# Optimization experiments

Hardware: AMD Instinct MI355X
Metric: run time of the kernel (lower is better)

## Reference

```python
"""Two-layer interleaved hybrid decoder trunk (causal).

Layer i uses token mixer (i mod 2): 0 -> multi-scale retention (chunkwise recurrent form),
1 -> forgetting attention (softmax attention with cumulative log-forget-gate bias).
Every layer: macaron half-step SwiGLU, token mixer, macaron half-step SwiGLU, then a
Gemma-3n style gated per-layer input embedding. Pre-RMSNorm everywhere, one final RMSNorm.

Inputs:
  x            (BATCH, SEQ, D_MODEL)
  p            (DEPTH, BATCH, SEQ, D_PLE)
  norm_w       (DEPTH, 4, D_MODEL)           gains: ffn1, mixer, ffn2, per-layer-input gate
  ffn_w_in     (DEPTH, 2, D_MODEL, 2*D_FF)   [gate | up] for the two half FFNs
  ffn_w_out    (DEPTH, 2, D_FF, D_MODEL)
  ret_w_in     (N_RET, D_MODEL, RET_IN)      [q | k | v | g]
  ret_gn_w     (N_RET, RET_HEADS, RET_DV)
  ret_w_out    (N_RET, RET_HEADS*RET_DV, D_MODEL)
  fox_w_in     (N_FOX, D_MODEL, FOX_IN)      [q | k | v | forget logits]
  fox_b_f      (N_FOX, FOX_HEADS)
  fox_w_out    (N_FOX, D_MODEL, D_MODEL)
  ple_w_proj   (DEPTH, D_PLE, D_MODEL)
  ple_w_gate   (DEPTH, D_MODEL, D_MODEL)
  final_norm_w (D_MODEL,)
Output: (BATCH, SEQ, D_MODEL)
"""
import jax, jax.numpy as jnp
from jax import lax

D_MODEL = 1024
BATCH = 8
SEQ = 4096
DEPTH = 2

N_MIXERS = 2
N_RET = (DEPTH + 1) // 2
N_FOX = DEPTH // 2
D_PLE = 256
D_FF = 2816
EPS = 1e-6
RET_DK = 256
RET_HEADS = D_MODEL // RET_DK
RET_DV = 2 * RET_DK
RET_CHUNK = 128
ROPE_BASE = 10000.0
RET_IN = RET_HEADS * (2 * RET_DK + 2 * RET_DV)
FOX_DH = 64
FOX_HEADS = D_MODEL // FOX_DH
FOX_BLOCK = 128
FOX_IN = 3 * FOX_HEADS * FOX_DH + FOX_HEADS


def rmsnorm(x, w):
    xf = x.astype(jnp.float32)
    y = xf * lax.rsqrt(jnp.mean(xf * xf, axis=-1, keepdims=True) + EPS)
    return (y * w.astype(jnp.float32)).astype(x.dtype)


def swiglu(x, w_in, w_out):
    g, u = jnp.split(x @ w_in, 2, axis=-1)
    return (jax.nn.silu(g) * u) @ w_out


def rotary(x, pos):
    half = x.shape[-1] // 2
    inv_freq = ROPE_BASE ** (-jnp.arange(half, dtype=jnp.float32) / half)
    ang = pos[:, None] * inv_freq[None, :]
    cos = jnp.cos(ang)[None, :, None, :]
    sin = jnp.sin(ang)[None, :, None, :]
    xf = x.astype(jnp.float32)
    x1, x2 = xf[..., :half], xf[..., half:]
    return jnp.concatenate([x1 * cos - x2 * sin, x1 * sin + x2 * cos], axis=-1).astype(x.dtype)


def retention(h, w_in, gn_w, w_out):
    B, S, _ = h.shape
    H, DK, DV, C = RET_HEADS, RET_DK, RET_DV, RET_CHUNK
    NC = S // C
    q, k, v, g = jnp.split(h @ w_in, [H * DK, 2 * H * DK, 2 * H * DK + H * DV], axis=-1)
    pos = jnp.arange(S, dtype=jnp.float32)
    q = rotary(q.reshape(B, S, H, DK), pos)
    k = rotary(k.reshape(B, S, H, DK), pos) * (DK ** -0.5)
    v = v.reshape(B, S, H, DV)
    log_gamma = jnp.log1p(-jnp.exp2(-5.0 - jnp.arange(H, dtype=jnp.float32)))
    idx = jnp.arange(C, dtype=jnp.float32)
    diff = idx[:, None] - idx[None, :]
    decay_intra = jnp.where(diff[None] >= 0,
                            jnp.exp(log_gamma[:, None, None] * jnp.maximum(diff, 0.0)[None]), 0.0)
    zeta = jnp.exp(log_gamma[:, None] * (C - 1 - idx)[None, :])
    xi = jnp.exp(log_gamma[:, None] * (idx + 1)[None, :]).T
    gamma_c = jnp.exp(log_gamma * C)

    def to_chunks(t):
        return t.reshape(B, NC, C, H, t.shape[-1]).transpose(1, 0, 2, 3, 4)

    def step(state, inp):
        qc, kc, vc = inp
        qf, kf, vf = (t.astype(jnp.float32) for t in (qc, kc, vc))
        s = jnp.einsum('bqhd,bkhd->bhqk', qf, kf) * decay_intra[None]
        inner = jnp.einsum('bhqk,bkhe->bqhe', s, vf)
        cross = jnp.einsum('bqhd,bhde->bqhe', qf, state) * xi[None, :, :, None]
        new_state = gamma_c[None, :, None, None] * state + jnp.einsum('bkhd,hk,bkhe->bhde', kf, zeta, vf)
        return new_state, (inner + cross).astype(qc.dtype)

    state0 = jnp.zeros((B, H, DK, DV), jnp.float32)
    _, o = lax.scan(step, state0, (to_chunks(q), to_chunks(k), to_chunks(v)))
    o = o.transpose(1, 0, 2, 3, 4).reshape(B, S, H, DV)
    o = rmsnorm(o, gn_w)
    y = jax.nn.silu(g) * o.reshape(B, S, H * DV)
    return y @ w_out


def forgetting_attention(h, w_in, b_f, w_out):
    B, S, D = h.shape
    H, DH, Q = FOX_HEADS, FOX_DH, FOX_BLOCK
    NB = S // Q
    q, k, v, fz = jnp.split(h @ w_in, [H * DH, 2 * H * DH, 3 * H * DH], axis=-1)
    q = q.reshape(B, S, H, DH).transpose(0, 2, 1, 3)
    k = k.reshape(B, S, H, DH).transpose(0, 2, 1, 3)
    v = v.reshape(B, S, H, DH).transpose(0, 2, 1, 3)
    log_f = jax.nn.log_sigmoid(fz.astype(jnp.float32) + b_f.astype(jnp.float32))
    c = jnp.cumsum(log_f, axis=1).transpose(0, 2, 1)
    kpos = jnp.arange(S)
    scale = DH ** -0.5

    def block(i):
        start = i * Q
        qb = lax.dynamic_slice_in_dim(q, start, Q, axis=2)
        cb = lax.dynamic_slice_in_dim(c, start, Q, axis=2)
        logits = (jnp.einsum('bhqd,bhkd->bhqk', qb, k).astype(jnp.float32) * scale
                  + cb[..., None] - c[:, :, None, :])
        qpos = start + jnp.arange(Q)
        logits = jnp.where((kpos[None, :] <= qpos[:, None])[None, None], logits, -jnp.inf)
        w = jax.nn.softmax(logits, axis=-1)
        return jnp.einsum('bhqk,bhkd->bhqd', w.astype(v.dtype), v)

    o = lax.map(block, jnp.arange(NB))
    o = o.transpose(1, 0, 3, 2, 4).reshape(B, S, H * DH)
    return o @ w_out


def setup_inputs(seed: int = 0) -> dict:
    key = jax.random.key(seed)
    ks = jax.random.split(key, 14)
    f32 = jnp.float32
    nrm = lambda k, shape, fan: jax.random.normal(k, shape, f32) * (fan ** -0.5)
    return {
        "x": jax.random.normal(ks[0], (BATCH, SEQ, D_MODEL), f32),
        "p": jax.random.normal(ks[1], (DEPTH, BATCH, SEQ, D_PLE), f32),
        "norm_w": 1.0 + 0.02 * jax.random.normal(ks[2], (DEPTH, 4, D_MODEL), f32),
        "ffn_w_in": nrm(ks[3], (DEPTH, 2, D_MODEL, 2 * D_FF), D_MODEL),
        "ffn_w_out": nrm(ks[4], (DEPTH, 2, D_FF, D_MODEL), D_FF),
        "ret_w_in": nrm(ks[5], (N_RET, D_MODEL, RET_IN), D_MODEL),
        "ret_gn_w": 1.0 + 0.02 * jax.random.normal(ks[6], (N_RET, RET_HEADS, RET_DV), f32),
        "ret_w_out": nrm(ks[7], (N_RET, RET_HEADS * RET_DV, D_MODEL), RET_HEADS * RET_DV),
        "fox_w_in": nrm(ks[8], (N_FOX, D_MODEL, FOX_IN), D_MODEL),
        "fox_b_f": jax.random.uniform(ks[9], (N_FOX, FOX_HEADS), f32, 1.0, 4.0),
        "fox_w_out": nrm(ks[10], (N_FOX, D_MODEL, D_MODEL), D_MODEL),
        "ple_w_proj": nrm(ks[11], (DEPTH, D_PLE, D_MODEL), D_PLE),
        "ple_w_gate": nrm(ks[12], (DEPTH, D_MODEL, D_MODEL), D_MODEL),
        "final_norm_w": 1.0 + 0.02 * jax.random.normal(ks[13], (D_MODEL,), f32),
    }


def reference(x, p, norm_w, ffn_w_in, ffn_w_out, ret_w_in, ret_gn_w, ret_w_out,
              fox_w_in, fox_b_f, fox_w_out, ple_w_proj, ple_w_gate, final_norm_w):
    h = x
    for i in range(DEPTH):
        nw = norm_w[i]
        h = h + 0.5 * swiglu(rmsnorm(h, nw[0]), ffn_w_in[i, 0], ffn_w_out[i, 0])
        hn = rmsnorm(h, nw[1])
        j = i // N_MIXERS
        if i % N_MIXERS == 0:
            h = h + retention(hn, ret_w_in[j], ret_gn_w[j], ret_w_out[j])
        else:
            h = h + forgetting_attention(hn, fox_w_in[j], fox_b_f[j], fox_w_out[j])
        h = h + 0.5 * swiglu(rmsnorm(h, nw[2]), ffn_w_in[i, 1], ffn_w_out[i, 1])
        gate = jax.nn.sigmoid(rmsnorm(h, nw[3]) @ ple_w_gate[i])
        h = h + gate * (p[i] @ ple_w_proj[i])
    return rmsnorm(h, final_norm_w)
```

## Files before the change

kernel.hip:

```cpp
#include <hip/hip_runtime.h>
#include <hip/hip_cooperative_groups.h>
#include <cstdio>
#include <cstdint>
namespace cg = cooperative_groups;
#define GAS __attribute__((address_space(1)))
#define LAS __attribute__((address_space(3)))
namespace pg8 {
#define PG8_LAS __attribute__((address_space(3)))
typedef unsigned short bf16_t;
typedef short bf16x8 __attribute__((ext_vector_type(8)));
typedef float f32x4 __attribute__((ext_vector_type(4)));
typedef unsigned u32x4 __attribute__((ext_vector_type(4)));
constexpr int BM = 256, BK = 64, HALF = 128, HTB = HALF * BK * 2  , STAGE_BYTES = 8 * HTB, NXCD = 8, WGM = 8;

__host__ __device__ __forceinline__ int lds_byte(int r, int c) { const int st = (r >> 4) * 2 + (c >> 5), rr = r & 15, cc = c & 31, ob = rr * 64 + cc * 2; return st * 1024 + (ob ^ (((ob >> 9) & 1) << 5)); }
__host__ __device__ __forceinline__ void stage_rc(int b, int& R, int& C) { const int st = b / 1024, sb = b % 1024, swz = sb ^ (((sb >> 9) & 1) << 5); R = (st >> 1) * 16 + swz / 64; C = (st & 1) * 32 + (swz % 64) / 2; }
__host__ __device__ __forceinline__ int perm32(int rho) { const int n = rho >> 4, i = rho & 15; return 8 * (i >> 2) + 4 * n + (i & 3); }

struct Unit { int pm, pn; };
struct Gemm { const bf16_t* A; const bf16_t* Bt; int M, N, K; };

struct StaticOrder {
    int nM, nN, nwg, G, c;
    __host__ __device__ void init(int M, int N, int G_, int c_) { nM = M / BM; nN = N / BM; nwg = nM * nN; G = G_; c = c_; }
    __host__ __device__ bool next(int i, Unit& u) const {
        const long L = (long)i * G + c; if (L >= nwg) return false;
        int wgid = (int)L; { const int q = nwg / NXCD, r = nwg % NXCD, xcd = wgid % NXCD, off = wgid / NXCD; wgid = (xcd < r ? xcd * (q + 1) : r * (q + 1) + (xcd - r) * q) + off; }
        const int nig = WGM * nN, gid = wgid / nig, fm = gid * WGM, gsz = (nM - fm) < WGM ? (nM - fm) : WGM;
        u.pm = fm + ((wgid % nig) % gsz); u.pn = (wgid % nig) / gsz; return true;
    }
    __device__ __forceinline__ void a_ready(const Unit&) const {}
    __device__ __forceinline__ void done(const Unit&) const {}
};
__device__ __forceinline__ unsigned cvt_pk_bf16(float lo, float hi) { unsigned r; asm volatile("v_cvt_pk_bf16_f32 %0, %1, %2" : "=v"(r) : "v"(lo), "v"(hi)); return r; }
__device__ __forceinline__ u32x4 pack8(const f32x4 v0, const f32x4 v1) { u32x4 w; w.x = cvt_pk_bf16(v0[0], v0[1]); w.y = cvt_pk_bf16(v0[2], v0[3]); w.z = cvt_pk_bf16(v1[0], v1[1]); w.w = cvt_pk_bf16(v1[2], v1[3]); return w; }
__device__ __forceinline__ float bflo(unsigned u) { return __uint_as_float(u << 16); }
__device__ __forceinline__ float bfhi(unsigned u) { return __uint_as_float(u & 0xffff0000u); }
__device__ __forceinline__ void unpack8(const u32x4 w, f32x4& v0, f32x4& v1) { v0 = (f32x4){bflo(w.x), bfhi(w.x), bflo(w.y), bfhi(w.y)}; v1 = (f32x4){bflo(w.z), bfhi(w.z), bflo(w.w), bfhi(w.w)}; }
__device__ __forceinline__ float sigm(float x) { return __builtin_amdgcn_rcpf(1.0f + __builtin_amdgcn_exp2f(-1.4426950408889634f * x)); }
__device__ __forceinline__ f32x4 silu4(const f32x4 x) { return (f32x4){x[0] * sigm(x[0]), x[1] * sigm(x[1]), x[2] * sigm(x[2]), x[3] * sigm(x[3])}; }
__device__ __forceinline__ f32x4 sigm4(const f32x4 x) { return (f32x4){sigm(x[0]), sigm(x[1]), sigm(x[2]), sigm(x[3])}; }
__device__ __forceinline__ float sum16(const float* p) { const f32x4* q = (const f32x4*)p; const f32x4 a = q[0], b = q[1], c = q[2], d = q[3];
    return (((a[0] + a[1]) + (a[2] + a[3])) + ((b[0] + b[1]) + (b[2] + b[3]))) + (((c[0] + c[1]) + (c[2] + c[3])) + ((d[0] + d[1]) + (d[2] + d[3]))); }
__device__ __forceinline__ float rinv_of(const float* ss, int r) { return 1.0f / sqrtf(sum16(ss + (size_t)r * 16) * (1.0f / 1024.0f) + 1e-6f); }
#define EPI_ARGS const f32x4 (&acc)[2][2][4][2], const Unit& u, int wr, int wc, int fr, int fq
#define EPI_ROWS(ai, m) (u.pm * BM + (ai) * HALF + wr * 64 + (m) * 16 + fr)

struct EpiSwiglu { static constexpr bool PERM = true, AFTER_DRAIN = false; bf16_t* act; const float* ss;
    __device__ __forceinline__ void operator()(EPI_ARGS) const {
        const int col0 = u.pn * HALF + wc * 32 + 8 * fq;
#pragma unroll
        for (int ai = 0; ai < 2; ++ai)
#pragma unroll
            for (int m = 0; m < 4; ++m) { const int r = EPI_ROWS(ai, m); const float ri = rinv_of(ss, r);
                const f32x4 a0 = silu4(acc[ai][0][m][0] * ri) * (acc[ai][1][m][0] * ri), a1 = silu4(acc[ai][0][m][1] * ri) * (acc[ai][1][m][1] * ri);
                *(u32x4*)(act + (size_t)r * 2816 + col0) = pack8(a0, a1); }
    }
};
struct EpiRes { static constexpr bool PERM = true, AFTER_DRAIN = false; const bf16_t* rin; bf16_t* rout; float* ssn; float scale;
    __device__ __forceinline__ void operator()(EPI_ARGS) const {
#pragma unroll
        for (int ai = 0; ai < 2; ++ai)
#pragma unroll
            for (int m = 0; m < 4; ++m) { const int r = EPI_ROWS(ai, m); float sq = 0.f;
#pragma unroll
                for (int bj = 0; bj < 2; ++bj) { const size_t off = (size_t)r * 1024 + u.pn * BM + bj * HALF + wc * 32 + 8 * fq;
                    f32x4 h0, h1; unpack8(*(const u32x4*)(rin + off), h0, h1);
                    const f32x4 v0 = h0 + acc[ai][bj][m][0] * scale, v1 = h1 + acc[ai][bj][m][1] * scale;
                    *(u32x4*)(rout + off) = pack8(v0, v1);
                    sq += (v0[0] * v0[0] + v0[1] * v0[1]) + (v0[2] * v0[2] + v0[3] * v0[3]) + (v1[0] * v1[0] + v1[1] * v1[1]) + (v1[2] * v1[2] + v1[3] * v1[3]); }
                sq += __shfl_xor(sq, 16); sq += __shfl_xor(sq, 32); if (fq == 0) ssn[(size_t)r * 16 + u.pn * 4 + wc] = sq; }
    }
};
template <bool F32OUT> struct EpiPle { static constexpr bool PERM = true, AFTER_DRAIN = false; const bf16_t* rin; bf16_t* rout; float* fout; float* ssn; const float* ss; const bf16_t* pp;
    __device__ __forceinline__ void operator()(EPI_ARGS) const {
#pragma unroll
        for (int ai = 0; ai < 2; ++ai)
#pragma unroll
            for (int m = 0; m < 4; ++m) { const int r = EPI_ROWS(ai, m); const float ri = rinv_of(ss, r); float sq = 0.f;
#pragma unroll
                for (int bj = 0; bj < 2; ++bj) { const size_t off = (size_t)r * 1024 + u.pn * BM + bj * HALF + wc * 32 + 8 * fq;
                    f32x4 p0, p1, h0, h1; unpack8(*(const u32x4*)(pp + off), p0, p1); unpack8(*(const u32x4*)(rin + off), h0, h1);
                    const f32x4 v0 = h0 + sigm4(acc[ai][bj][m][0] * ri) * p0, v1 = h1 + sigm4(acc[ai][bj][m][1] * ri) * p1;
                    if (F32OUT) { *(f32x4*)(fout + off) = v0; *(f32x4*)(fout + off + 4) = v1; }
                    else { *(u32x4*)(rout + off) = pack8(v0, v1);
                        sq += (v0[0] * v0[0] + v0[1] * v0[1]) + (v0[2] * v0[2] + v0[3] * v0[3]) + (v1[0] * v1[0] + v1[1] * v1[1]) + (v1[2] * v1[2] + v1[3] * v1[3]); } }
                if (!F32OUT) { sq += __shfl_xor(sq, 16); sq += __shfl_xor(sq, 32); if (fq == 0) ssn[(size_t)r * 16 + u.pn * 4 + wc] = sq; } }
    }
};
struct EpiPlain { static constexpr bool PERM = true, AFTER_DRAIN = false; bf16_t* O; int ldc; const float* ss; int split_cols; size_t split_stride; float scale0;
    __device__ __forceinline__ void operator()(EPI_ARGS) const {
        int colt = u.pn * BM; bf16_t* base = O; float sc = 1.f;
        if (split_cols) { const int t = colt / split_cols; base += (size_t)t * split_stride; colt -= t * split_cols; if (t == 0) sc = scale0; }
        const int col0 = colt + wc * 32 + 8 * fq;
#pragma unroll
        for (int ai = 0; ai < 2; ++ai)
#pragma unroll
            for (int m = 0; m < 4; ++m) { const int r = EPI_ROWS(ai, m); const float ri = (ss ? rinv_of(ss, r) : 1.0f) * sc;
#pragma unroll
                for (int bj = 0; bj < 2; ++bj) *(u32x4*)(base + (size_t)r * ldc + col0 + bj * HALF) = pack8(acc[ai][bj][m][0] * ri, acc[ai][bj][m][1] * ri); }
    }
};
struct EpiRetIn { static constexpr bool PERM = true, AFTER_DRAIN = false; bf16_t* Qt; bf16_t* Kt; bf16_t* V; const float* ss; const float* rope  ;
    __device__ __forceinline__ void operator()(EPI_ARGS) const {
        const int pn = u.pn;
        if (pn >= 8) {
            const int col0 = (pn - 8) * BM + wc * 32 + 8 * fq;
#pragma unroll
            for (int ai = 0; ai < 2; ++ai)
#pragma unroll
                for (int m = 0; m < 4; ++m) { const int r = EPI_ROWS(ai, m); const float ri = rinv_of(ss, r);
#pragma unroll
                    for (int bj = 0; bj < 2; ++bj) *(u32x4*)(V + (size_t)r * 2048 + col0 + bj * HALF) = pack8(acc[ai][bj][m][0] * ri, acc[ai][bj][m][1] * ri); }
            return;
        }
        const bool isk = pn >= 4; const int hd = pn & 3; bf16_t* outp = isk ? Kt : Qt;
        const float lg = log2f(1.0f - exp2f(-5.0f - (float)hd));
// ... 414 lines not shown
};

__device__ __forceinline__ XcdBarrier xcd_barrier_post(unsigned* bar, volatile LAS unsigned* st) {
    XcdBarrier b; b.bar = bar; b.x = xb_xcc_id(); b.st = st;
    if (threadIdx.x == 0) (void)xb_add(&bar[XB_XCNT(b.x)], 1u);
    return b;
}
__device__ __forceinline__ void xcd_barrier_complete(unsigned* bar, unsigned x, unsigned& nloc, unsigned& nx) {
    const unsigned G = gridDim.x * gridDim.y * gridDim.z;
    unsigned sum, cnt, mine, sp = 0u;
    for (;;) {
        sum = 0u; cnt = 0u; mine = 0u;
#pragma unroll
        for (unsigned j = 0; j < 16; ++j) { const unsigned c = xb_ld(&bar[XB_XCNT(j)]); sum += c; cnt += (c > 0u) ? 1u : 0u; mine = (j == x) ? c : mine; }
        if (sum == G) break;
        __builtin_amdgcn_s_sleep(1);
        if ((++sp & 255u) == 0u) { if (xb_ld(&bar[XB_TMO])) break; if (sp > XB_SPIN_CAP) { atomicAdd(&bar[XB_TMO], 1u); break; } }
    }
    nloc = mine > 0u ? mine : 1u; nx = cnt > 0u ? cnt : 1u;
}

__device__ __forceinline__ void xcd_barrier(const XcdBarrier& b) {
    asm volatile("s_waitcnt vmcnt(0)" ::: "memory");
    __syncthreads();
    if (threadIdx.x == 0) {
        unsigned* bar = b.bar;
        __builtin_amdgcn_s_waitcnt(0);
        unsigned nloc = b.st[0], nx = b.st[1];
        if (nloc == 0u) { xcd_barrier_complete(bar, b.x, nloc, nx); b.st[0] = nloc; b.st[1] = nx; }
        const unsigned old = xb_add(&bar[XB_XSUB(b.x)], 1u);
        const unsigned gen = old / nloc;
        if (old + 1u == (gen + 1u) * nloc) {
            __builtin_amdgcn_fence(__ATOMIC_RELEASE, "agent");
            asm volatile("s_waitcnt vmcnt(0)" ::: "memory");
            const unsigned og = xb_add(&bar[XB_TOP], 1u);
            const unsigned tg = og / nx;
            if (og + 1u == (tg + 1u) * nx) xb_add(&bar[XB_TOPGEN], 1u);
            else XB_SPIN(xb_ld(&bar[XB_TOPGEN]) == tg, bar);
            __builtin_amdgcn_fence(__ATOMIC_ACQUIRE, "agent");
            xb_add(&bar[XB_XGEN(b.x)], 1u);
            asm volatile("s_waitcnt vmcnt(0)" ::: "memory");
        } else {
            XB_SPIN(xb_ld(&bar[XB_XGEN(b.x)]) == gen, bar);
            __builtin_amdgcn_fence(__ATOMIC_ACQUIRE, "agent");
            asm volatile("s_waitcnt vmcnt(0)" ::: "memory");
        }
    }
    __syncthreads();
}
constexpr int BATCH = 8, SEQ = 4096, DM = 1024, T = BATCH * SEQ, DFF = 2816, DPLE = 256;
constexpr int NWAVES = 8;
typedef unsigned short bf16;
typedef unsigned v4u __attribute__((ext_vector_type(4)));
typedef unsigned v2u __attribute__((ext_vector_type(2)));
typedef float f32x4 __attribute__((ext_vector_type(4)));
typedef short bf16x8 __attribute__((ext_vector_type(8)));
typedef short v4i16 __attribute__((ext_vector_type(4)));
__device__ __forceinline__ unsigned f2bf(float f) { unsigned u = __builtin_bit_cast(unsigned, f); return (u + 0x7fffu + ((u >> 16) & 1u)) >> 16; }
__device__ __forceinline__ unsigned pk2(float lo, float hi) { return f2bf(lo) | (f2bf(hi) << 16); }

constexpr size_t MiB = 1u << 20;
constexpr size_t WS_SS = 456 * MiB;
constexpr size_t WS_HSS = 474 * MiB;
constexpr size_t WS_BAR = 1856 * 1024;
constexpr size_t WS_LOGF = 2 * MiB;
constexpr size_t WS_ROPE = 4 * MiB;
constexpr size_t WS_WFFI = 8 * MiB;
constexpr size_t WS_WFFO = 52 * MiB;
constexpr size_t WS_WRIN = 74 * MiB;
constexpr size_t WS_WRG = 82 * MiB;
constexpr size_t WS_WRO = 86 * MiB;
constexpr size_t WS_WFIN = 90 * MiB;
constexpr size_t WS_WFZ = 96 * MiB;
constexpr size_t WS_WFO = 97 * MiB;
constexpr size_t WS_WPG = 99 * MiB;
constexpr size_t WS_WPP = 103 * MiB;
constexpr size_t WS_HB = 104 * MiB;
constexpr size_t WS_PB = 168 * MiB;
constexpr size_t WS_POOL = 200 * MiB;
constexpr size_t WS_END = 482 * MiB;
constexpr int LDS_BYTES = 147456, RING_BYTES = 131072;

namespace ret {
constexpr int KP = 544, VP = 144, PPI = 144;
constexpr int L_K = 0, L_V = L_K + 64 * KP, L_P = L_V + 64 * VP, L_ST = L_P + 64 * PPI, L_END = L_ST + 64 * KP;
static_assert(L_END <= RING_BYTES, "retention LDS");
#define MFMA16(a, b, c) __builtin_amdgcn_mfma_f32_16x16x32_bf16((a), (b), (c), 0, 0, 0)
__device__ __forceinline__ bf16x8 trfrag(const LAS char* p, int pitch) {
    const v4i16 lo = __builtin_amdgcn_ds_read_tr16_b64_v4i16((LAS v4i16*)p), hi = __builtin_amdgcn_ds_read_tr16_b64_v4i16((LAS v4i16*)(p + 4 * pitch));
    return (bf16x8){lo[0], lo[1], lo[2], lo[3], hi[0], hi[1], hi[2], hi[3]};
}
__device__ __forceinline__ void ret_phase(LAS char* L, const bf16* Qt, const bf16* Kt, bf16* VO, float* hss, int vcu, bool live = true) {
    int tid_ = threadIdx.x; asm volatile("" : "+v"(tid_));
    const int tid = tid_, lane = tid & 63, w = __builtin_amdgcn_readfirstlane(tid >> 6), m16 = lane & 15, g = lane >> 4, q4 = m16 >> 2, p4 = lane & 3;
    const int ib = w >> 1, half = w & 1;
    const int bh = vcu >> 3, es = vcu & 7, b = bh >> 2, h = bh & 3;
    const float lg = log2f(1.0f - exp2f(-5.0f - (float)h)), gC = exp2f(64.0f * lg);
    const size_t tok0 = (size_t)b * SEQ;
    const bf16* kbase = Kt + tok0 * 1024 + h * 256 + (size_t)(tid >> 5) * 1024 + (tid & 31) * 8;
    const bf16* vbase = VO + tok0 * 2048 + h * 512 + es * 64 + (size_t)(tid >> 3) * 2048 + (tid & 7) * 8;
    const bf16* qbase = Qt + tok0 * 1024 + h * 256 + (size_t)(16 * ib + m16) * 1024 + 8 * g;
    for (int i = tid; i < 64 * KP / 16; i += 512) *(LAS v4u*)(L + L_ST + 16 * i) = (v4u){0u, 0u, 0u, 0u};
    f32x4 st[2][4];
#pragma unroll
    for (int a = 0; a < 2; ++a)
#pragma unroll
        for (int e = 0; e < 4; ++e) st[a][e] = (f32x4){0.f, 0.f, 0.f, 0.f};
    v4u kreg[4], vreg; bf16x8 qn[8];
#define RET_LOAD(c) do { _Pragma("unroll") for (int u_ = 0; u_ < 4; ++u_) kreg[u_] = *(const v4u*)(kbase + (size_t)((c) * 64 + 16 * u_) * 1024); \
        vreg = *(const v4u*)(vbase + (size_t)(c) * 64 * 2048); \
        _Pragma("unroll") for (int s_ = 0; s_ < 8; ++s_) qn[s_] = *(const bf16x8*)(qbase + (size_t)(c) * 64 * 1024 + 32 * s_); } while (0)
    RET_LOAD(0);
    const int troff_k = (8 * g + q4) * KP + 8 * p4, troff_v = (8 * g + q4) * VP + 8 * p4;
    for (int c = 0; c < 64; ++c) {
#pragma unroll
        for (int u_ = 0; u_ < 4; ++u_) *(LAS v4u*)(L + L_K + ((tid >> 5) + 16 * u_) * KP + (tid & 31) * 16) = kreg[u_];
        *(LAS v4u*)(L + L_V + (tid >> 3) * VP + (tid & 7) * 16) = vreg;
        bf16x8 qf[8];
#pragma unroll
        for (int s = 0; s < 8; ++s) qf[s] = qn[s];
        __syncthreads();
        if (c + 1 < 64) RET_LOAD(c + 1);
#pragma unroll
        for (int jj = 0; jj < 2; ++jj) { const int jb = 2 * half + jj; f32x4 sa = (f32x4){0.f, 0.f, 0.f, 0.f};
#pragma unroll
            for (int s = 0; s < 8; ++s) { const bf16x8 a = *(const LAS bf16x8*)(L + L_K + (16 * jb + m16) * KP + (32 * s + 8 * g) * 2); sa = MFMA16(a, qf[s], sa); }
            const int il = 16 * ib + m16, j0 = 16 * jb + 4 * g;
            const float s0 = (j0 + 0 <= il) ? sa[0] : 0.f, s1 = (j0 + 1 <= il) ? sa[1] : 0.f, s2 = (j0 + 2 <= il) ? sa[2] : 0.f, s3 = (j0 + 3 <= il) ? sa[3] : 0.f;
            *(LAS v2u*)(L + L_P + il * PPI + j0 * 2) = (v2u){pk2(s0, s1), pk2(s2, s3)}; }
        f32x4 oa[2];
#pragma unroll
        for (int ee = 0; ee < 2; ++ee) { const int eb = 2 * half + ee; oa[ee] = (f32x4){0.f, 0.f, 0.f, 0.f};
#pragma unroll
            for (int s = 0; s < 8; ++s) { const bf16x8 a = *(const LAS bf16x8*)(L + L_ST + (16 * eb + m16) * KP + (32 * s + 8 * g) * 2); oa[ee] = MFMA16(a, qf[s], oa[ee]); } }
        __syncthreads();
        bf16x8 vt[2][4];
#pragma unroll
        for (int ks = 0; ks < 2; ++ks)
#pragma unroll
            for (int eb = 0; eb < 4; ++eb) vt[ks][eb] = trfrag(L + L_V + (32 * ks) * VP + (16 * eb) * 2 + troff_v, VP);
#pragma unroll
        for (int ks = 0; ks < 2; ++ks) { const bf16x8 pf = *(const LAS bf16x8*)(L + L_P + (16 * ib + m16) * PPI + (32 * ks + 8 * g) * 2);
            if (half == 0) { oa[0] = MFMA16(vt[ks][0], pf, oa[0]); oa[1] = MFMA16(vt[ks][1], pf, oa[1]); }
            else           { oa[0] = MFMA16(vt[ks][2], pf, oa[0]); oa[1] = MFMA16(vt[ks][3], pf, oa[1]); } }
        { const size_t tok = tok0 + (size_t)c * 64 + 16 * ib + m16; float sq = 0.f;
#pragma unroll
            for (int ee = 0; ee < 2; ++ee) { const f32x4 o = oa[ee]; sq += (o[0] * o[0] + o[1] * o[1]) + (o[2] * o[2] + o[3] * o[3]);
                if (live) *(v2u*)(VO + tok * 2048 + h * 512 + es * 64 + 16 * (2 * half + ee) + 4 * g) = (v2u){pk2(o[0], o[1]), pk2(o[2], o[3])}; }
            sq += __shfl_xor(sq, 16); sq += __shfl_xor(sq, 32); if (g == 0 && live) hss[(tok * 4 + h) * 16 + es * 2 + half] = sq; }
#pragma unroll
        for (int ks = 0; ks < 2; ++ks)
#pragma unroll
            for (int dd = 0; dd < 2; ++dd) { const bf16x8 kt = trfrag(L + L_K + (32 * ks) * KP + (16 * (2 * w + dd)) * 2 + troff_k, KP);
#pragma unroll
                for (int eb = 0; eb < 4; ++eb) st[dd][eb] = MFMA16(kt, vt[ks][eb], st[dd][eb]); }
#pragma unroll
        for (int dd = 0; dd < 2; ++dd)
#pragma unroll
            for (int eb = 0; eb < 4; ++eb) { st[dd][eb] = st[dd][eb] * gC; const f32x4 s = st[dd][eb];
                *(LAS v2u*)(L + L_ST + (16 * eb + m16) * KP + (16 * (2 * w + dd) + 4 * g) * 2) = (v2u){pk2(s[0], s[1]), pk2(s[2], s[3])}; }
        __syncthreads();
    }
#undef RET_LOAD
}
}

struct Args { const float* in[14]; float* out; unsigned char* ws; };
struct Frame { LAS unsigned char* lds; int tid, lane, wave, vcu, G; };

__device__ __forceinline__ float wave_sum(float v) {
#pragma unroll
    for (int o = 1; o < 64; o <<= 1) v += __shfl_xor(v, o);
    return v;
}
__device__ __forceinline__ void prep_item(const float* W, int K, int Nsrc, bf16* WT, int rows, int mode, int coloff, const float* ks, LAS float* scr, int item, int lane) {
    const int nblk = rows / 32, kb = item / nblk, nb = item % nblk, k0 = 64 * kb, n0 = 32 * nb;
    const int src0 = mode ? (((n0 >> 7) & 1) * DFF + 128 * (n0 >> 8) + (n0 & 127)) : (coloff + n0);
    float wv[32];
#pragma unroll
    for (int i = 0; i < 32; ++i) { const int kk = 2 * i + (lane >> 5); wv[i] = __builtin_nontemporal_load(W + (size_t)(k0 + kk) * Nsrc + src0 + (lane & 31)); }
#pragma unroll
    for (int i = 0; i < 32; ++i) { const int kk = 2 * i + (lane >> 5); scr[kk * 33 + (lane & 31)] = wv[i]; }
    asm volatile("s_waitcnt lgkmcnt(0)" ::: "memory");
    const int c = lane & 7;
    float sc[8];
#pragma unroll
    for (int x = 0; x < 8; ++x) sc[x] = ks ? ks[k0 + 8 * c + x] : 1.0f;
#pragma unroll
    for (int j = 0; j < 4; ++j) { const int n = (lane >> 3) + 8 * j; const LAS float* s = scr + (8 * c) * 33 + n;
        v4u o; o.x = pk2(s[0 * 33] * sc[0], s[1 * 33] * sc[1]); o.y = pk2(s[2 * 33] * sc[2], s[3 * 33] * sc[3]); o.z = pk2(s[4 * 33] * sc[4], s[5 * 33] * sc[5]); o.w = pk2(s[6 * 33] * sc[6], s[7 * 33] * sc[7]);
        *(v4u*)(WT + (size_t)(n0 + n) * K + k0 + 8 * c) = o; }
    asm volatile("s_waitcnt lgkmcnt(0)" ::: "memory");
}
#define PREP(Wp, K_, Nsrc_, WTp, rows_, mode_, coloff_, ksp) do { const int nit_ = ((K_) / 64) * ((rows_) / 32); \
    for (int it_ = gw; it_ < nit_; it_ += NGW) prep_item((Wp), (K_), (Nsrc_), (WTp), (rows_), (mode_), (coloff_), (ksp), scr, it_, F.lane); } while (0)

typedef const volatile __attribute__((address_space(4))) unsigned long long* kargp_t;
#define KARG(i) ((unsigned long long)(*((kargp_t)__builtin_amdgcn_kernarg_segment_ptr() + (i))))
#define KIN(i) ((const float*)KARG(i))
#define KOUT ((float*)KARG(14))
#define KWS ((unsigned char*)KARG(15))
#define SEAM() do { XcdBarrier b_; b_.bar = (unsigned*)(KWS + WS_BAR); b_.x = xb_xcc_id(); b_.st = (volatile LAS unsigned*)(F.lds + RING_BYTES) + 8; xcd_barrier(b_); } while (0)
#define GEMM_PHASE(EpiT, Aop, Bop, N_, K_, Eobj) do { pg8::Gemm g_{(const pg8::bf16_t*)(Aop), (const pg8::bf16_t*)(Bop), T, (N_), (K_)}; pg8::StaticOrder S_; S_.init(T, (N_), F.G, (int)blockIdx.x); \
        pg8::gemm_phase<EpiT, pg8::StaticOrder, true, true>(F.lds, g_, S_, (Eobj)); } while (0)

__device__ __forceinline__ void p0_prologue(const Frame& F) {
    unsigned char* ws = KWS;
    const float* norm_w = KIN(2);
    float* SS = (float*)(ws + WS_SS); float* HSS = (float*)(ws + WS_HSS);
    const int gw = F.vcu * NWAVES + F.wave, NGW = F.G * NWAVES, gtid = gw * 64 + F.lane, NGT = NGW * 64;
    LAS float* scr = (LAS float*)(F.lds + F.wave * 16384);
    { float* ROPE = (float*)(ws + WS_ROPE);
      for (int i = gtid; i < 4096 * 128; i += NGT) { const int pos = i >> 7, j = i & 127;
        const float inv = exp2f(-(float)j * (13.287712379549449f / 128.0f)); const float ang = (float)pos * inv;
        double tr = (double)ang * 0.15915494309189535; tr -= rint(tr); const float tf = (float)tr;
        ROPE[2 * i] = __builtin_amdgcn_cosf(tf); ROPE[2 * i + 1] = __builtin_amdgcn_sinf(tf); } }
    { const float* x = KIN(0); bf16* HB = (bf16*)(ws + WS_HB);
      for (int m = gw; m < T / 2; m += NGW) {
        f32x4 v[2][4];
#pragma unroll
        for (int rr = 0; rr < 2; ++rr)
#pragma unroll
            for (int j = 0; j < 4; ++j) v[rr][j] = __builtin_nontemporal_load((const f32x4*)(x + (size_t)(m + rr * (T / 2)) * DM) + F.lane + 64 * j);
#pragma unroll
        for (int rr = 0; rr < 2; ++rr) { float s = 0.f; unsigned long long* o8 = (unsigned long long*)(HB + (size_t)(m + rr * (T / 2)) * DM) + F.lane;
#pragma unroll
            for (int j = 0; j < 4; ++j) { const f32x4 q = v[rr][j]; s += (q.x * q.x + q.y * q.y) + (q.z * q.z + q.w * q.w); o8[64 * j] = (unsigned long long)pk2(q.x, q.y) | ((unsigned long long)pk2(q.z, q.w) << 32); }
            s = wave_sum(s); if (F.lane < 16) SS[(size_t)(m + rr * (T / 2)) * 16 + F.lane] = F.lane == 0 ? s : 0.f; } } }
    { const float* pin = KIN(1); bf16* PB = (bf16*)(ws + WS_PB);
      for (int i = gtid; i < 2 * T * DPLE / 16; i += NGT) { f32x4 v[4];
#pragma unroll
        for (int j = 0; j < 4; ++j) v[j] = __builtin_nontemporal_load((const f32x4*)pin + (size_t)j * (2 * T * DPLE / 16) + i);
#pragma unroll
        for (int j = 0; j < 4; ++j) ((unsigned long long*)PB)[(size_t)j * (2 * T * DPLE / 16) + i] = (unsigned long long)pk2(v[j].x, v[j].y) | ((unsigned long long)pk2(v[j].z, v[j].w) << 32); } }
    { const float* fox_w_in = KIN(8); bf16* WFZ = (bf16*)(ws + WS_WFZ);
      for (int i = gtid; i < 16 * 1024; i += NGT) { const int n = i >> 10, k = i & 1023; WFZ[i] = (bf16)f2bf(fox_w_in[(size_t)k * 3088 + 3072 + n] * norm_w[(4 + 1) * DM + k]); } }
#pragma unroll 1
    for (int fi = 0; fi < 4; ++fi) { const int li = fi >> 1, f = fi & 1;
        PREP(KIN(3) + (size_t)fi * DM * 2 * DFF, DM, 2 * DFF, (bf16*)(ws + WS_WFFI) + (size_t)fi * 2 * DFF * DM, 2 * DFF, 1, 0, norm_w + (li * 4 + (f ? 2 : 0)) * DM);
        PREP(KIN(4) + (size_t)fi * DFF * DM, DFF, DM, (bf16*)(ws + WS_WFFO) + (size_t)fi * DM * DFF, DM, 0, 0, (const float*)nullptr); }
    PREP(KIN(5), DM, 6144, (bf16*)(ws + WS_WRIN), 4096, 0, 0, norm_w + 1 * DM);
    PREP(KIN(5), DM, 6144, (bf16*)(ws + WS_WRG), 2048, 0, 4096, norm_w + 1 * DM);
    PREP(KIN(7), 2048, DM, (bf16*)(ws + WS_WRO), DM, 0, 0, (const float*)nullptr);
    PREP(KIN(8), DM, 3088, (bf16*)(ws + WS_WFIN), 3072, 0, 0, norm_w + (4 + 1) * DM);
    PREP(KIN(10), DM, DM, (bf16*)(ws + WS_WFO), DM, 0, 0, (const float*)nullptr);
#pragma unroll 1
    for (int li = 0; li < 2; ++li) {
        PREP(KIN(12) + (size_t)li * DM * DM, DM, DM, (bf16*)(ws + WS_WPG) + (size_t)li * DM * DM, DM, 0, 0, norm_w + (li * 4 + 3) * DM);
        PREP(KIN(11) + (size_t)li * DPLE * DM, DPLE, DM, (bf16*)(ws + WS_WPP) + (size_t)li * DM * DPLE, DM, 0, 0, (const float*)nullptr); }
}

template <int LI> __device__ __forceinline__ bf16* resid() { return LI ? (bf16*)KOUT : (bf16*)(KWS + WS_HB); }
template <int FI, int SITE, bool WITH_PP> __device__ __forceinline__ void ffn_half(const Frame& F, cg::grid_group& grid) {
#ifdef PROBE_FFI
    { unsigned char* ws = KWS; pg8::EpiSwiglu E{(pg8::bf16_t*)(ws + WS_POOL), (const float*)(ws + WS_SS) + (size_t)SITE * T * 16};
      GEMM_PHASE(pg8::EpiSwiglu, resid<(FI >> 1)>(), (bf16*)(ws + WS_WFFI) + (size_t)FI * 2 * DFF * DM, 2 * DFF, DM, E); }
    SEAM();
#endif
    { unsigned char* ws = KWS; pg8::EpiSwiglu E{(pg8::bf16_t*)(ws + WS_POOL), (const float*)(ws + WS_SS) + (size_t)SITE * T * 16};
      GEMM_PHASE(pg8::EpiSwiglu, resid<(FI >> 1)>(), (bf16*)(ws + WS_WFFI) + (size_t)FI * 2 * DFF * DM, 2 * DFF, DM, E); }
    SEAM();
    { unsigned char* ws = KWS; bf16* R = resid<(FI >> 1)>(); pg8::EpiRes E{(const pg8::bf16_t*)R, (pg8::bf16_t*)R, (float*)(ws + WS_SS) + (size_t)(SITE + 1) * T * 16, 0.5f};
      GEMM_PHASE(pg8::EpiRes, ws + WS_POOL, (bf16*)(ws + WS_WFFO) + (size_t)FI * DM * DFF, DM, DFF, E); }
    if (WITH_PP) { unsigned char* ws = KWS; constexpr int LI = FI >> 1; pg8::EpiPlain E{(pg8::bf16_t*)(ws + WS_POOL + 176 * MiB), DM, (const float*)nullptr, 0, 0, 1.0f};
      GEMM_PHASE(pg8::EpiPlain, (bf16*)(ws + WS_PB) + (size_t)LI * T * DPLE, (bf16*)(ws + WS_WPP) + (size_t)LI * DM * DPLE, DM, DPLE, E); }
    SEAM();
}
template <int LI> __device__ __forceinline__ void ple_phase(const Frame& F, cg::grid_group& grid) {
    { unsigned char* ws = KWS; float* SS = (float*)(ws + WS_SS); bf16* R = resid<LI>();
      pg8::EpiPle<LI == 1> E{(const pg8::bf16_t*)R, (pg8::bf16_t*)KOUT, (float*)(ws + WS_POOL), SS + (size_t)(4 * LI + 4) * T * 16, SS + (size_t)(4 * LI + 3) * T * 16, (const pg8::bf16_t*)(ws + WS_POOL + 176 * MiB)};
      GEMM_PHASE(pg8::EpiPle<LI == 1>, R, (bf16*)(ws + WS_WPG) + (size_t)LI * DM * DM, DM, DM, E); }
    SEAM();
}
__device__ __forceinline__ void retention_mixer(const Frame& F, cg::grid_group& grid) {
    { unsigned char* ws = KWS; pg8::EpiRetIn E{(pg8::bf16_t*)(ws + WS_POOL), (pg8::bf16_t*)(ws + WS_POOL + 64 * MiB), (pg8::bf16_t*)(ws + WS_POOL + 128 * MiB), (const float*)(ws + WS_SS) + (size_t)T * 16, (const float*)(ws + WS_ROPE)};
      GEMM_PHASE(pg8::EpiRetIn, ws + WS_HB, ws + WS_WRIN, 4096, DM, E); }
    SEAM();
#ifdef PROBE_RET
    { unsigned char* ws = KWS; ret::ret_phase((LAS char*)F.lds, (const bf16*)(ws + WS_POOL), (const bf16*)(ws + WS_POOL + 64 * MiB), (bf16*)(ws + WS_POOL + 128 * MiB), (float*)(ws + WS_HSS), F.vcu, KARG(15) == 1ull); }
    SEAM();
#endif
    { unsigned char* ws = KWS; ret::ret_phase((LAS char*)F.lds, (const bf16*)(ws + WS_POOL), (const bf16*)(ws + WS_POOL + 64 * MiB), (bf16*)(ws + WS_POOL + 128 * MiB), (float*)(ws + WS_HSS), F.vcu); }
    SEAM();
    { unsigned char* ws = KWS; pg8::EpiRetGate E{(pg8::bf16_t*)(ws + WS_POOL + 128 * MiB), (const float*)(ws + WS_SS) + (size_t)T * 16, (const float*)(ws + WS_HSS), KIN(6)};
// ... 109 lines not shown
```

Before: 4.246 ms.

## Double-buffer retention K/V in LDS and defer output stores to next chunk

```diff
diff --git a/kernel.hip b/kernel.hip
--- a/kernel.hip
+++ b/kernel.hip
@@ -32,7 +32,8 @@
     __device__ __forceinline__ void a_ready(const Unit&) const {}
     __device__ __forceinline__ void done(const Unit&) const {}
 };
-__device__ __forceinline__ unsigned cvt_pk_bf16(float lo, float hi) { unsigned r; asm volatile("v_cvt_pk_bf16_f32 %0, %1, %2" : "=v"(r) : "v"(lo), "v"(hi)); return r; }
+typedef float f32x2_t __attribute__((ext_vector_type(2))); typedef __bf16 bf16x2_t __attribute__((ext_vector_type(2)));
+__device__ __forceinline__ unsigned cvt_pk_bf16(float lo, float hi) { const f32x2_t v = {lo, hi}; const bf16x2_t b = __builtin_convertvector(v, bf16x2_t); return __builtin_bit_cast(unsigned, b); }
 __device__ __forceinline__ u32x4 pack8(const f32x4 v0, const f32x4 v1) { u32x4 w; w.x = cvt_pk_bf16(v0[0], v0[1]); w.y = cvt_pk_bf16(v0[2], v0[3]); w.z = cvt_pk_bf16(v1[0], v1[1]); w.w = cvt_pk_bf16(v1[2], v1[3]); return w; }
 __device__ __forceinline__ float bflo(unsigned u) { return __uint_as_float(u << 16); }
 __device__ __forceinline__ float bfhi(unsigned u) { return __uint_as_float(u & 0xffff0000u); }
@@ -613,14 +614,15 @@
 constexpr int LDS_BYTES = 147456, RING_BYTES = 131072;
 
 namespace ret {
-constexpr int KP = 544, VP = 144, PPI = 144;
-constexpr int L_K = 0, L_V = L_K + 64 * KP, L_P = L_V + 64 * VP, L_ST = L_P + 64 * PPI, L_END = L_ST + 64 * KP;
+constexpr int KP = 528, VP = 144, PPI = 144;
+constexpr int L_K = 0, L_V = L_K + 2 * 64 * KP, L_P = L_V + 2 * 64 * VP, L_ST = L_P + 64 * PPI, L_END = L_ST + 64 * KP;
 static_assert(L_END <= RING_BYTES, "retention LDS");
 #define MFMA16(a, b, c) __builtin_amdgcn_mfma_f32_16x16x32_bf16((a), (b), (c), 0, 0, 0)
 __device__ __forceinline__ bf16x8 trfrag(const LAS char* p, int pitch) {
     const v4i16 lo = __builtin_amdgcn_ds_read_tr16_b64_v4i16((LAS v4i16*)p), hi = __builtin_amdgcn_ds_read_tr16_b64_v4i16((LAS v4i16*)(p + 4 * pitch));
     return (bf16x8){lo[0], lo[1], lo[2], lo[3], hi[0], hi[1], hi[2], hi[3]};
 }
+__device__ __forceinline__ v2u pk4(const f32x4 v) { return (v2u){pg8::cvt_pk_bf16(v[0], v[1]), pg8::cvt_pk_bf16(v[2], v[3])}; }
 __device__ __forceinline__ void ret_phase(LAS char* L, const bf16* Qt, const bf16* Kt, bf16* VO, float* hss, int vcu, bool live = true) {
     int tid_ = threadIdx.x; asm volatile("" : "+v"(tid_));
     const int tid = tid_, lane = tid & 63, w = __builtin_amdgcn_readfirstlane(tid >> 6), m16 = lane & 15, g = lane >> 4, q4 = m16 >> 2, p4 = lane & 3;
@@ -638,61 +640,77 @@
 #pragma unroll
         for (int e = 0; e < 4; ++e) st[a][e] = (f32x4){0.f, 0.f, 0.f, 0.f};
     v4u kreg[4], vreg; bf16x8 qn[8];
-#define RET_LOAD(c) do { _Pragma("unroll") for (int u_ = 0; u_ < 4; ++u_) kreg[u_] = *(const v4u*)(kbase + (size_t)((c) * 64 + 16 * u_) * 1024); \
-        vreg = *(const v4u*)(vbase + (size_t)(c) * 64 * 2048); \
-        _Pragma("unroll") for (int s_ = 0; s_ < 8; ++s_) qn[s_] = *(const bf16x8*)(qbase + (size_t)(c) * 64 * 1024 + 32 * s_); } while (0)
-    RET_LOAD(0);
+#define RET_LOADKV(c) do { _Pragma("unroll") for (int u_ = 0; u_ < 4; ++u_) kreg[u_] = *(const v4u*)(kbase + (size_t)((c) * 64 + 16 * u_) * 1024); \
+        vreg = *(const v4u*)(vbase + (size_t)(c) * 64 * 2048); } while (0)
+#define RET_LOADQ(c) do { _Pragma("unroll") for (int s_ = 0; s_ < 8; ++s_) qn[s_] = *(const bf16x8*)(qbase + (size_t)(c) * 64 * 1024 + 32 * s_); } while (0)
+#define RET_STAGE(bf) do { _Pragma("unroll") for (int u_ = 0; u_ < 4; ++u_) *(LAS v4u*)(L + L_K + (bf) * 64 * KP + ((tid >> 5) + 16 * u_) * KP + (tid & 31) * 16) = kreg[u_]; \
+        *(LAS v4u*)(L + L_V + (bf) * 64 * VP + (tid >> 3) * VP + (tid & 7) * 16) = vreg; } while (0)
+    v2u opk[2]; float osq = 0.f; opk[0] = (v2u){0u, 0u}; opk[1] = (v2u){0u, 0u};
+#define RET_OSTORE(c) do { const size_t tok_ = tok0 + (size_t)(c) * 64 + 16 * ib + m16; if (live) { \
+        *(v2u*)(VO + tok_ * 2048 + h * 512 + es * 64 + 16 * (2 * half) + 4 * g) = opk[0]; *(v2u*)(VO + tok_ * 2048 + h * 512 + es * 64 + 16 * (2 * half + 1) + 4 * g) = opk[1]; \
+        if (g == 0) hss[(tok_ * 4 + h) * 16 + es * 2 + half] = osq; } } while (0)
+    RET_LOADKV(0); RET_LOADQ(0);
+    RET_STAGE(0);
+    RET_LOADKV(1);
     const int troff_k = (8 * g + q4) * KP + 8 * p4, troff_v = (8 * g + q4) * VP + 8 * p4;
     for (int c = 0; c < 64; ++c) {
-#pragma unroll
-        for (int u_ = 0; u_ < 4; ++u_) *(LAS v4u*)(L + L_K + ((tid >> 5) + 16 * u_) * KP + (tid & 31) * 16) = kreg[u_];
-        *(LAS v4u*)(L + L_V + (tid >> 3) * VP + (tid & 7) * 16) = vreg;
+        const LAS char* LK = L + L_K + (c & 1) * 64 * KP; const LAS char* LV = L + L_V + (c & 1) * 64 * VP;
         bf16x8 qf[8];
 #pragma unroll
         for (int s = 0; s < 8; ++s) qf[s] = qn[s];
         __syncthreads();
-        if (c + 1 < 64) RET_LOAD(c + 1);
-#pragma unroll
-        for (int jj = 0; jj < 2; ++jj) { const int jb = 2 * half + jj; f32x4 sa = (f32x4){0.f, 0.f, 0.f, 0.f};
-#pragma unroll
-            for (int s = 0; s < 8; ++s) { const bf16x8 a = *(const LAS bf16x8*)(L + L_K + (16 * jb + m16) * KP + (32 * s + 8 * g) * 2); sa = MFMA16(a, qf[s], sa); }
+        if (c + 1 < 64) { RET_STAGE((c + 1) & 1); RET_LOADQ(c + 1); if (c + 2 < 64) RET_LOADKV(c + 2); }
+        if (c > 0) RET_OSTORE(c - 1);
+        bf16x8 fr0[8], fr1[8];
+#pragma unroll
+        for (int s = 0; s < 8; ++s) { fr0[s] = *(const LAS bf16x8*)(LK + (16 * (2 * half) + m16) * KP + (32 * s + 8 * g) * 2); fr1[s] = *(const LAS bf16x8*)(LK + (16 * (2 * half + 1) + m16) * KP + (32 * s + 8 * g) * 2); }
+        __builtin_amdgcn_sched_barrier(0);
+        f32x4 sab[2]; sab[0] = (f32x4){0.f, 0.f, 0.f, 0.f}; sab[1] = (f32x4){0.f, 0.f, 0.f, 0.f};
+#pragma unroll
+        for (int s = 0; s < 8; ++s) { sab[0] = MFMA16(fr0[s], qf[s], sab[0]); sab[1] = MFMA16(fr1[s], qf[s], sab[1]); }
+#pragma unroll
+        for (int s = 0; s < 8; ++s) { fr0[s] = *(const LAS bf16x8*)(L + L_ST + (16 * (2 * half) + m16) * KP + (32 * s + 8 * g) * 2); fr1[s] = *(const LAS bf16x8*)(L + L_ST + (16 * (2 * half + 1) + m16) * KP + (32 * s + 8 * g) * 2); }
+        __builtin_amdgcn_sched_barrier(0);
+#pragma unroll
+        for (int jj = 0; jj < 2; ++jj) { const int jb = 2 * half + jj; const f32x4 sa = sab[jj];
             const int il = 16 * ib + m16, j0 = 16 * jb + 4 * g;
-            const float s0 = (j0 + 0 <= il) ? sa[0] : 0.f, s1 = (j0 + 1 <= il) ? sa[1] : 0.f, s2 = (j0 + 2 <= il) ? sa[2] : 0.f, s3 = (j0 + 3 <= il) ? sa[3] : 0.f;
-            *(LAS v2u*)(L + L_P + il * PPI + j0 * 2) = (v2u){pk2(s0, s1), pk2(s2, s3)}; }
-        f32x4 oa[2];
-#pragma unroll
-        for (int ee = 0; ee < 2; ++ee) { const int eb = 2 * half + ee; oa[ee] = (f32x4){0.f, 0.f, 0.f, 0.f};
-#pragma unroll
-            for (int s = 0; s < 8; ++s) { const bf16x8 a = *(const LAS bf16x8*)(L + L_ST + (16 * eb + m16) * KP + (32 * s + 8 * g) * 2); oa[ee] = MFMA16(a, qf[s], oa[ee]); } }
+            const f32x4 sm = (f32x4){(j0 + 0 <= il) ? sa[0] : 0.f, (j0 + 1 <= il) ? sa[1] : 0.f, (j0 + 2 <= il) ? sa[2] : 0.f, (j0 + 3 <= il) ? sa[3] : 0.f};
+            *(LAS v2u*)(L + L_P + il * PPI + j0 * 2) = pk4(sm); }
+        f32x4 oa[2]; oa[0] = (f32x4){0.f, 0.f, 0.f, 0.f}; oa[1] = (f32x4){0.f, 0.f, 0.f, 0.f};
+#pragma unroll
+        for (int s = 0; s < 8; ++s) { oa[0] = MFMA16(fr0[s], qf[s], oa[0]); oa[1] = MFMA16(fr1[s], qf[s], oa[1]); }
         __syncthreads();
         bf16x8 vt[2][4];
 #pragma unroll
         for (int ks = 0; ks < 2; ++ks)
 #pragma unroll
-            for (int eb = 0; eb < 4; ++eb) vt[ks][eb] = trfrag(L + L_V + (32 * ks) * VP + (16 * eb) * 2 + troff_v, VP);
+            for (int eb = 0; eb < 4; ++eb) vt[ks][eb] = trfrag(LV + (32 * ks) * VP + (16 * eb) * 2 + troff_v, VP);
 #pragma unroll
         for (int ks = 0; ks < 2; ++ks) { const bf16x8 pf = *(const LAS bf16x8*)(L + L_P + (16 * ib + m16) * PPI + (32 * ks + 8 * g) * 2);
             if (half == 0) { oa[0] = MFMA16(vt[ks][0], pf, oa[0]); oa[1] = MFMA16(vt[ks][1], pf, oa[1]); }
             else           { oa[0] = MFMA16(vt[ks][2], pf, oa[0]); oa[1] = MFMA16(vt[ks][3], pf, oa[1]); } }
-        { const size_t tok = tok0 + (size_t)c * 64 + 16 * ib + m16; float sq = 0.f;
-#pragma unroll
-            for (int ee = 0; ee < 2; ++ee) { const f32x4 o = oa[ee]; sq += (o[0] * o[0] + o[1] * o[1]) + (o[2] * o[2] + o[3] * o[3]);
-                if (live) *(v2u*)(VO + tok * 2048 + h * 512 + es * 64 + 16 * (2 * half + ee) + 4 * g) = (v2u){pk2(o[0], o[1]), pk2(o[2], o[3])}; }
-            sq += __shfl_xor(sq, 16); sq += __shfl_xor(sq, 32); if (g == 0 && live) hss[(tok * 4 + h) * 16 + es * 2 + half] = sq; }
+        { float sq = 0.f;
+#pragma unroll
+            for (int ee = 0; ee < 2; ++ee) { const f32x4 o = oa[ee]; sq += (o[0] * o[0] + o[1] * o[1]) + (o[2] * o[2] + o[3] * o[3]); opk[ee] = pk4(o); }
+            sq += __shfl_xor(sq, 16); sq += __shfl_xor(sq, 32); osq = sq; }
 #pragma unroll
         for (int ks = 0; ks < 2; ++ks)
 #pragma unroll
-            for (int dd = 0; dd < 2; ++dd) { const bf16x8 kt = trfrag(L + L_K + (32 * ks) * KP + (16 * (2 * w + dd)) * 2 + troff_k, KP);
+            for (int dd = 0; dd < 2; ++dd) { const bf16x8 kt = trfrag(LK + (32 * ks) * KP + (16 * (2 * w + dd)) * 2 + troff_k, KP);
 #pragma unroll
                 for (int eb = 0; eb < 4; ++eb) st[dd][eb] = MFMA16(kt, vt[ks][eb], st[dd][eb]); }
 #pragma unroll
         for (int dd = 0; dd < 2; ++dd)
 #pragma unroll
-            for (int eb = 0; eb < 4; ++eb) { st[dd][eb] = st[dd][eb] * gC; const f32x4 s = st[dd][eb];
-                *(LAS v2u*)(L + L_ST + (16 * eb + m16) * KP + (16 * (2 * w + dd) + 4 * g) * 2) = (v2u){pk2(s[0], s[1]), pk2(s[2], s[3])}; }
-        __syncthreads();
-    }
-#undef RET_LOAD
+            for (int eb = 0; eb < 4; ++eb) { st[dd][eb] = st[dd][eb] * gC;
+                *(LAS v2u*)(L + L_ST + (16 * eb + m16) * KP + (16 * (2 * w + dd) + 4 * g) * 2) = pk4(st[dd][eb]); }
+    }
+    RET_OSTORE(63);
+    __syncthreads();
+#undef RET_OSTORE
+#undef RET_LOADKV
+#undef RET_LOADQ
+#undef RET_STAGE
 }
 }
 
@@ -728,9 +746,9 @@
 
 typedef const volatile __attribute__((address_space(4))) unsigned long long* kargp_t;
 #define KARG(i) ((unsigned long long)(*((kargp_t)__builtin_amdgcn_kernarg_segment_ptr() + (i))))
-#define KIN(i) ((const float*)KARG(i))
-#define KOUT ((float*)KARG(14))
-#define KWS ((unsigned char*)KARG(15))
+#define KIN(i) ((const float*)(const GAS float*)KARG(i))
+#define KOUT ((float*)(GAS float*)KARG(14))
+#define KWS ((unsigned char*)(GAS unsigned char*)KARG(15))
 #define SEAM() do { XcdBarrier b_; b_.bar = (unsigned*)(KWS + WS_BAR); b_.x = xb_xcc_id(); b_.st = (volatile LAS unsigned*)(F.lds + RING_BYTES) + 8; xcd_barrier(b_); } while (0)
 #define GEMM_PHASE(EpiT, Aop, Bop, N_, K_, Eobj) do { pg8::Gemm g_{(const pg8::bf16_t*)(Aop), (const pg8::bf16_t*)(Bop), T, (N_), (K_)}; pg8::StaticOrder S_; S_.init(T, (N_), F.G, (int)blockIdx.x); \
         pg8::gemm_phase<EpiT, pg8::StaticOrder, true, true>(F.lds, g_, S_, (Eobj)); } while (0)
```

After: 4.172 ms. About the same (-1.7%).
